# Performance work log

Measured on AMD Instinct MI355X. Metric: run time of the kernel, lower is better.

## Reference

```python
"""Hybrid chunk-causal streaming-encoder layer (DEPTH layers, post-norm DeepNorm, adaLN conditioning).

Inputs:
  x (BATCH, SEQ, D_MODEL) float32 residual stream; c (BATCH, D_MODEL) float32 conditioning vector;
  per-layer parameters stacked on a leading DEPTH axis.
Output: (BATCH, SEQ, D_MODEL).

Per layer:
  token-mixing sub-layer: h = adaLN(LN(x), c); ONE combined input projection whose columns are partitioned into
    [diff-attn q | k | v | gMLP u | gMLP v]; head group B = differential attention (8 heads, NoPE, block-causal
    chunk mask, swept over 128-query blocks); head group A = chunked gMLP spatial gating (8 channel groups, 128x128
    position-mixing matrix per group, chunk-causal mask inside each 128 block); outputs concatenated -> ONE output
    projection; x <- LN(alpha*x + gate*mix).
  channel sub-layer: squared-ReLU MLP on adaLN(LN(x), c); x <- LN(alpha*x + gate*mlp).
"""
import math
import jax, jax.numpy as jnp
from jax import lax

D_MODEL = 2048
BATCH = 4
SEQ = 4096
DEPTH = 1

CHUNK = 64
MIX_WIDTH = D_MODEL
ATTN_WIDTH = MIX_WIDTH // 2
GMLP_WIDTH = MIX_WIDTH - ATTN_WIDTH
DIFF_HEAD_DIM = 64
DIFF_HEADS = ATTN_WIDTH // (2 * DIFF_HEAD_DIM)
Q_BLOCK = 128
GMLP_BLOCK = 128
GMLP_GROUPS = 8
GMLP_GROUP_DIM = GMLP_WIDTH // GMLP_GROUPS
IN_WIDTH = 3 * ATTN_WIDTH + 2 * GMLP_WIDTH
D_FF = 4 * D_MODEL
N_MOD = 6
DEEPNORM_ALPHA = (2.0 * DEPTH) ** 0.25
DEEPNORM_BETA = (8.0 * DEPTH) ** -0.25
LN_EPS = 1e-5


def _ln(x):
    """Parameter-free LayerNorm over the last axis, float32 statistics."""
    xf = x.astype(jnp.float32)
    mu = jnp.mean(xf, axis=-1, keepdims=True)
    var = jnp.mean(jnp.square(xf - mu), axis=-1, keepdims=True)
    return (xf - mu) * lax.rsqrt(var + LN_EPS)


def _rms(x):
    xf = x.astype(jnp.float32)
    return xf * lax.rsqrt(jnp.mean(jnp.square(xf), axis=-1, keepdims=True) + LN_EPS)


def diff_attention(q, k, v, lam, subln_g, lambda_init):
    """Differential attention, NoPE, block-causal chunk mask.
    q, k: (B, S, H, 2, Dh); v: (B, S, H, 2*Dh); lam: scalar. Returns (B, S, H*2*Dh)."""
    b, s, h, _, dh = q.shape
    nblk = s // Q_BLOCK
    scale = dh ** -0.5
    kf = k.astype(jnp.float32)
    vf = v.astype(jnp.float32)
    k_chunk = jnp.arange(s) // CHUNK
    qb = q.astype(jnp.float32).reshape(b, nblk, Q_BLOCK, h, 2, dh).transpose(1, 0, 2, 3, 4, 5)
    neg = jnp.finfo(jnp.float32).min

    def one_block(args):
        q_blk, i = args
        q_chunk = (i * Q_BLOCK + jnp.arange(Q_BLOCK)) // CHUNK
        mask = k_chunk[None, :] <= q_chunk[:, None]
        sc = jnp.einsum('bqhcd,bkhcd->bhcqk', q_blk, kf) * scale
        p = jax.nn.softmax(jnp.where(mask, sc, neg), axis=-1)
        w = p[:, :, 0] - lam * p[:, :, 1]
        return jnp.einsum('bhqk,bkhe->bqhe', w, vf)

    out = lax.map(one_block, (qb, jnp.arange(nblk)))
    out = out.transpose(1, 0, 2, 3, 4).reshape(b, s, h, 2 * dh)
    out = _rms(out) * subln_g * (1.0 - lambda_init)
    return out.reshape(b, s, h * 2 * dh)


def gmlp_spatial_gate(u, vg, ln_g, ln_b, ws, bs):
    """Chunked gMLP spatial gating: u * (W_s v + b) within 128-position blocks.
    u, vg: (B, S, G, dg); ln_g, ln_b: (G, dg); ws: (G, T, T); bs: (G, T). Returns (B, S, G*dg)."""
    b, s, g, dg = u.shape
    nb = s // GMLP_BLOCK
    vn = _ln(vg) * ln_g + ln_b
    vb = vn.reshape(b, nb, GMLP_BLOCK, g, dg)
    pos = jnp.arange(GMLP_BLOCK)
    mask = (pos[:, None] // CHUNK) >= (pos[None, :] // CHUNK)
    wm = jnp.where(mask[None], ws.astype(jnp.float32), 0.0)
    mixed = jnp.einsum('gts,bnsgd->bntgd', wm, vb) + bs.T.astype(jnp.float32)[None, None, :, :, None]
    return (u.astype(jnp.float32) * mixed.reshape(b, s, g, dg)).reshape(b, s, g * dg)


def setup_inputs(seed: int = 0) -> dict:
    key = jax.random.key(seed)
    ks = jax.random.split(key, 24)
    f32 = jnp.float32
    n = lambda k, shape, s: jax.random.normal(k, shape, f32) * s
    L = DEPTH
    return {
        "x": jax.random.normal(ks[0], (BATCH, SEQ, D_MODEL), f32),
        "c": jax.random.normal(ks[1], (BATCH, D_MODEL), f32),
        "w_ada": n(ks[2], (L, D_MODEL, N_MOD * D_MODEL), 0.1 * D_MODEL ** -0.5),
        "b_ada": n(ks[3], (L, N_MOD * D_MODEL), 0.01),
        "w_in": n(ks[4], (L, D_MODEL, IN_WIDTH), D_MODEL ** -0.5),
        "lambda_q1": n(ks[5], (L, DIFF_HEAD_DIM), 0.1),
        "lambda_k1": n(ks[6], (L, DIFF_HEAD_DIM), 0.1),
        "lambda_q2": n(ks[7], (L, DIFF_HEAD_DIM), 0.1),
        "lambda_k2": n(ks[8], (L, DIFF_HEAD_DIM), 0.1),
        "subln_g": 1.0 + n(ks[9], (L, 2 * DIFF_HEAD_DIM), 0.02),
        "gmlp_ln_g": 1.0 + n(ks[10], (L, GMLP_GROUPS, GMLP_GROUP_DIM), 0.02),
        "gmlp_ln_b": n(ks[11], (L, GMLP_GROUPS, GMLP_GROUP_DIM), 0.02),
        "gmlp_ws": n(ks[12], (L, GMLP_GROUPS, GMLP_BLOCK, GMLP_BLOCK), GMLP_BLOCK ** -0.5),
        "gmlp_bs": 1.0 + n(ks[13], (L, GMLP_GROUPS, GMLP_BLOCK), 0.02),
        "w_out": n(ks[14], (L, MIX_WIDTH, D_MODEL), DEEPNORM_BETA * MIX_WIDTH ** -0.5),
        "ln1_g": 1.0 + n(ks[15], (L, D_MODEL), 0.02),
        "ln1_b": n(ks[16], (L, D_MODEL), 0.02),
        "w_ff1": n(ks[17], (L, D_MODEL, D_FF), D_MODEL ** -0.5),
        "w_ff2": n(ks[18], (L, D_FF, D_MODEL), DEEPNORM_BETA * D_FF ** -0.5),
        "ln2_g": 1.0 + n(ks[19], (L, D_MODEL), 0.02),
        "ln2_b": n(ks[20], (L, D_MODEL), 0.02),
    }


def reference(x, c, w_ada, b_ada, w_in, lambda_q1, lambda_k1, lambda_q2, lambda_k2, subln_g,
              gmlp_ln_g, gmlp_ln_b, gmlp_ws, gmlp_bs, w_out, ln1_g, ln1_b, w_ff1, w_ff2, ln2_g, ln2_b):
    b, s, d = x.shape
    out_dtype = x.dtype
    h_stream = x.astype(jnp.float32)
    c_act = jax.nn.silu(c.astype(jnp.float32))
    for l in range(DEPTH):
        mod = (c_act @ w_ada[l] + b_ada[l]).reshape(b, N_MOD, d)
        sh1, sc1, g1, sh2, sc2, g2 = [mod[:, i][:, None, :] for i in range(N_MOD)]

        a_in = _ln(h_stream) * (1.0 + sc1) + sh1
        proj = a_in @ w_in[l]
        q, k, v, u, vg = jnp.split(proj, [ATTN_WIDTH, 2 * ATTN_WIDTH, 3 * ATTN_WIDTH,
                                          3 * ATTN_WIDTH + GMLP_WIDTH], axis=-1)
        q = q.reshape(b, s, DIFF_HEADS, 2, DIFF_HEAD_DIM)
        k = k.reshape(b, s, DIFF_HEADS, 2, DIFF_HEAD_DIM)
        v = v.reshape(b, s, DIFF_HEADS, 2 * DIFF_HEAD_DIM)
        lambda_init = 0.8 - 0.6 * math.exp(-0.3 * l)
        lam = (jnp.exp(jnp.sum(lambda_q1[l] * lambda_k1[l]))
               - jnp.exp(jnp.sum(lambda_q2[l] * lambda_k2[l])) + lambda_init)
        attn_out = diff_attention(q, k, v, lam, subln_g[l], lambda_init)

        u = jax.nn.gelu(u).reshape(b, s, GMLP_GROUPS, GMLP_GROUP_DIM)
        vg = jax.nn.gelu(vg).reshape(b, s, GMLP_GROUPS, GMLP_GROUP_DIM)
        gmlp_out = gmlp_spatial_gate(u, vg, gmlp_ln_g[l], gmlp_ln_b[l], gmlp_ws[l], gmlp_bs[l])

        mix = jnp.concatenate([attn_out, gmlp_out], axis=-1) @ w_out[l]
        h_stream = _ln(DEEPNORM_ALPHA * h_stream + (1.0 + g1) * mix) * ln1_g[l] + ln1_b[l]

        m_in = _ln(h_stream) * (1.0 + sc2) + sh2
        ff = jnp.square(jax.nn.relu(m_in @ w_ff1[l])) @ w_ff2[l]
        h_stream = _ln(DEEPNORM_ALPHA * h_stream + (1.0 + g2) * ff) * ln2_g[l] + ln2_b[l]
    return h_stream.astype(out_dtype)
```

## Files before the change

### kernel.hip

```cpp
#include <hip/hip_runtime.h>
#include <hip/hip_bf16.h>
#include <cstdio>
#include <cstdint>
#include <cmath>
__device__ __forceinline__ int fresh_tid() { int t = threadIdx.x; asm volatile("" : "+v"(t)); return t; }
namespace pg8 {
#define PG8_LAS __attribute__((address_space(3)))
typedef unsigned short bf16_t;
typedef short bf16x8 __attribute__((ext_vector_type(8)));
typedef float f32x4 __attribute__((ext_vector_type(4)));
typedef unsigned u32x4 __attribute__((ext_vector_type(4)));
constexpr int BM = 256, BK = 64, HALF = 128, HTB = HALF * BK * 2  , STAGE_BYTES = 8 * HTB, NXCD = 8, WGM = 8;

__host__ __device__ __forceinline__ int lds_byte(int r, int c) { const int st = (r >> 4) * 2 + (c >> 5), rr = r & 15, cc = c & 31, ob = rr * 64 + cc * 2; return st * 1024 + (ob ^ (((ob >> 9) & 1) << 5)); }
__host__ __device__ __forceinline__ void stage_rc(int b, int& R, int& C) { const int st = b / 1024, sb = b % 1024, swz = sb ^ (((sb >> 9) & 1) << 5); R = (st >> 1) * 16 + swz / 64; C = (st & 1) * 32 + (swz % 64) / 2; }
__host__ __device__ __forceinline__ int perm32(int rho) { const int n = rho >> 4, i = rho & 15; return 8 * (i >> 2) + 4 * n + (i & 3); }

struct Unit { int pm, pn; };
struct Gemm { const bf16_t* A; const bf16_t* Bt; int M, N, K; };

struct StaticOrder {
    int nM, nN, nwg, G, c;
    __host__ __device__ void init(int M, int N, int G_, int c_) { nM = M / BM; nN = N / BM; nwg = nM * nN; G = G_; c = c_; }
    __host__ __device__ bool next(int i, Unit& u) const {
// ... 356 lines not shown
#define ENDW(tt) do { if ((tt) + 3 < NT) { WAIT_BAR(4); } else if ((tt) + 2 < NT) { WAIT_BAR(2); } else { WAIT_BAR(0); } } while (0)
    int t = 1;
    for (; t + 5 < NT; t += 2) {
        STEP(pB0, pB1, pA0, pA1, t, true, true, true, false);     WAIT_BAR(4); RESC(); ROT();
        STEP(pA0, pA1, pB0, pB1, t + 1, true, true, true, false); WAIT_BAR(4); RESC(); ROT();
    }
    for (; t + 1 < NT; t += 2) {
        STEP(pB0, pB1, pA0, pA1, t, (t + 3 < NT), (t + 1 < NT), (t + 1 < NT), false);       ENDW(t);     RESC(); ROT();
        STEP(pA0, pA1, pB0, pB1, t + 1, (t + 4 < NT), (t + 2 < NT), (t + 2 < NT), false);   ENDW(t + 1); RESC(); ROT();
    }
    STEP(pB0, pB1, pA0, pA1, NT - 1, false, false, false, true); RESC();
    { float sacc = 0.f;
#pragma unroll
      for (int r = 0; r < 16; ++r) sacc += pB0[r] + pB1[r];
      l_reg += sacc;
      pw0 = (u32x4){PKW(pB0, 0), PKW(pB0, 2), PKW(pB0, 4), PKW(pB0, 6)}; pw1 = (u32x4){PKW(pB0, 8), PKW(pB0, 10), PKW(pB0, 12), PKW(pB0, 14)};
      pw2 = (u32x4){PKW(pB1, 0), PKW(pB1, 2), PKW(pB1, 4), PKW(pB1, 6)}; pw3 = (u32x4){PKW(pB1, 8), PKW(pB1, 10), PKW(pB1, 12), PKW(pB1, 14)};
      const lds_cptr vp_ = vp0 + sl_cur;
#pragma unroll
      for (int d0 = 0; d0 < 4; ++d0) {
          VRD(0, 4 * d0); VRD(1, 4 * d0 + 1); VRD(2, 4 * d0 + 2); VRD(3, 4 * d0 + 3);
          o[d0] = MIX_MFMA(PAF(0), VFR(0), o[d0]); o[d0] = MIX_MFMA(PAF(1), VFR(1), o[d0]); o[d0] = MIX_MFMA(PAF(2), VFR(2), o[d0]); o[d0] = MIX_MFMA(PAF(3), VFR(3), o[d0]); } }
#undef DMA_K
#undef DMA_V
#undef ROT
#undef WAIT_BAR
#undef KRD1
#undef RESC
#undef PKW
#undef PAF
#undef VFR
#undef VRD
#undef GAPA
#undef GAPB
#undef EX
#undef STEP
#undef ENDW
    asm volatile("s_waitcnt vmcnt(0) lgkmcnt(0)\n\ts_barrier" ::: "memory");
    { auto rr = __builtin_amdgcn_permlane32_swap(__float_as_uint(l_reg), __float_as_uint(l_reg), false, false); l_reg = __uint_as_float(rr[0]) + __uint_as_float(rr[1]); }
    if (hi == 0) wsf[32 + r32] = l_reg;
    asm volatile("s_waitcnt lgkmcnt(0)" ::: "memory");
    LAS float* stg = (LAS float*)lds;
#pragma unroll
    for (int r = 0; r < 16; ++r) { const int row = 32 * g + crow(r, hi); const float rl = __builtin_amdgcn_rcpf(wsf[32 + crow(r, hi)]);
#pragma unroll
        for (int d0 = 0; d0 < 4; ++d0) { const int e = 32 * d0 + r32; stg[((c * 128 + row) * 32 + ((e >> 2) ^ (row & 7))) * 4 + (e & 3)] = o[d0][r] * rl; } }
    asm volatile("s_waitcnt lgkmcnt(0)\n\ts_barrier" ::: "memory");
    {
        const int row = tid >> 2, qd = tid & 3;
        f32x4 a[8]; float ss = 0.f;
#pragma unroll
        for (int i = 0; i < 8; ++i) { const int ph = (row * 32 + ((8 * qd + i) ^ (row & 7))) * 4;
            const f32x4 v0 = *(const LAS f32x4*)(stg + ph), v1 = *(const LAS f32x4*)(stg + 128 * 128 + ph);
            a[i] = v0 - v1 * lam; ss += (a[i][0] * a[i][0] + a[i][1] * a[i][1]) + (a[i][2] * a[i][2] + a[i][3] * a[i][3]); }
        ss += __shfl_xor(ss, 1); ss += __shfl_xor(ss, 2);
        const float rs = 0.8f / sqrtf(ss * (1.0f / 128.0f) + 1e-5f);
        bf16* op = MIXO + (rowbase + q0 + row) * MIXP + h * 128 + 32 * qd;
        const float* gp = subg + 32 * qd;
#pragma unroll
        for (int i = 0; i < 8; i += 2) { const f32x4 g0 = *(const f32x4*)(gp + 4 * i), g1 = *(const f32x4*)(gp + 4 * i + 4);
            const f32x4 x0 = a[i] * g0 * rs, x1 = a[i + 1] * g1 * rs;
            u32x4 w; w.x = cvtpk(x0[0], x0[1]); w.y = cvtpk(x0[2], x0[3]); w.z = cvtpk(x1[0], x1[1]); w.w = cvtpk(x1[2], x1[3]);
            *(u32x4*)(op + 4 * i) = w; }
    }
    asm volatile("s_waitcnt lgkmcnt(0)\n\ts_barrier" ::: "memory");
}

constexpr int G_WM = 0, G_WMP = 136, G_VN = 36864;
__device__ __forceinline__ void gmlp_load_wm(const float* ws_g, LAS unsigned char* lds) {
    const int tid = fresh_tid(), t = tid >> 2, s0 = (tid & 3) * 32;
#pragma unroll
    for (int i = 0; i < 4; ++i) { const f32x4 a = *(const f32x4*)(ws_g + t * 128 + s0 + 8 * i), b = *(const f32x4*)(ws_g + t * 128 + s0 + 8 * i + 4);
        const bool keep = (t >> 6) >= ((s0 + 8 * i) >> 6);
        u32x4 w; w.x = cvtpk(a[0], a[1]); w.y = cvtpk(a[2], a[3]); w.z = cvtpk(b[0], b[1]); w.w = cvtpk(b[2], b[3]);
        if (!keep) w = (u32x4){0u, 0u, 0u, 0u};
        *(LAS u32x4*)(lds + G_WM + (t * G_WMP + s0 + 8 * i) * 2) = w; }
}
__device__ __forceinline__ void gmlp_item(int b, int nb, int g, const bf16* P, bf16* MIXO, LAS unsigned char* lds, const float* lng, const float* lnb, const float* bsg) {
    const int tid = fresh_tid(), lane = tid & 63, r32 = lane & 31, hi = lane >> 5; const int wid = __builtin_amdgcn_readfirstlane(tid >> 6);
    const long rowbase = (long)b * SEQ + nb * 128;
    {
        const int s = tid >> 2, qd = tid & 3;
        const bf16* vp = P + (rowbase + s) * PITCH + COL_G + g * 128 + qd * 32;
        float v[32]; float sum = 0.f;
#pragma unroll
        for (int i = 0; i < 4; ++i) { const u32x4 w = *(const u32x4*)(vp + 8 * i);
#pragma unroll
            for (int j = 0; j < 4; ++j) { v[8 * i + 2 * j] = __uint_as_float(w[j] << 16); v[8 * i + 2 * j + 1] = __uint_as_float(w[j] & 0xffff0000u); } }
#pragma unroll
        for (int i = 0; i < 32; ++i) sum += v[i];
        sum += __shfl_xor(sum, 1); sum += __shfl_xor(sum, 2);
        const float mean = sum * (1.0f / 128.0f); float sq = 0.f;
#pragma unroll
        for (int i = 0; i < 32; ++i) { v[i] -= mean; sq += v[i] * v[i]; }
        sq += __shfl_xor(sq, 1); sq += __shfl_xor(sq, 2);
        const float rstd = 1.0f / sqrtf(sq * (1.0f / 128.0f) + 1e-5f);
        const float* gg = lng + g * 128 + qd * 32; const float* gb = lnb + g * 128 + qd * 32;
        LAS unsigned char* dst = lds + G_VN + ((qd * 8 + (s >> 4)) * 16 + (s & 15)) * 64;
#pragma unroll
        for (int i = 0; i < 4; ++i) { float y[8];
#pragma unroll
            for (int j = 0; j < 8; ++j) y[j] = v[8 * i + j] * rstd * gg[8 * i + j] + gb[8 * i + j];
            u32x4 w; w.x = cvtpk(y[0], y[1]); w.y = cvtpk(y[2], y[3]); w.z = cvtpk(y[4], y[5]); w.w = cvtpk(y[6], y[7]);
            *(LAS u32x4*)(dst + 16 * i) = w; }
    }
    asm volatile("s_waitcnt lgkmcnt(0)" ::: "memory"); __builtin_amdgcn_s_barrier(); asm volatile("" ::: "memory");
    const int tm = wid >> 1;
    const lds_cptr ap = (lds_cptr)lds + G_WM + ((32 * tm + r32) * G_WMP + 8 * hi) * 2;
    const lds_cptr vb = (lds_cptr)lds + G_VN + (8 * hi + ((lane & 15) >> 2)) * 64 + ((lane >> 4) & 1) * 32 + (lane & 3) * 8;
#pragma unroll
    for (int dd = 0; dd < 2; ++dd) { const int dn = (wid & 1) * 2 + dd;
        f32x16 acc = f32x16{};
#pragma unroll
        for (int ks = 0; ks < 8; ++ks) {
            const bf16x8 af = *(const LAS bf16x8*)(ap + ks * 32);
            const s16x4 lo = vtr(vb + (dn * 8 + ks) * 1024), hh = vtr(vb + (dn * 8 + ks) * 1024 + 256);
            const bf16x8 vf = (bf16x8){lo[0], lo[1], lo[2], lo[3], hh[0], hh[1], hh[2], hh[3]};
            acc = MIX_MFMA(af, vf, acc); }
        const int d = 32 * dn + r32;
#pragma unroll
        for (int r = 0; r < 16; ++r) { const int t = 32 * tm + crow(r, hi);
            const float uu = bf2f(P[(rowbase + t) * PITCH + COL_U + g * 128 + d]);
            const float val = uu * (acc[r] + bsg[g * 128 + t]);
            MIXO[(rowbase + t) * MIXP + 1024 + g * 128 + d] = (bf16)(cvtpk(val, val) & 0xffffu); }
    }
    asm volatile("s_waitcnt lgkmcnt(0)" ::: "memory"); __builtin_amdgcn_s_barrier(); asm volatile("" ::: "memory");
}
}

constexpr int NWAVES = 8;
constexpr int BATCH = 4, SEQ = 4096, D = 2048, M = BATCH * SEQ, INW = 5120, FF = 8192, NMOD = 6;
constexpr float LN_EPS = 1e-5f;
constexpr float DN_ALPHA = 1.189207115002721f;
constexpr size_t MiB = 1u << 20;
constexpr size_t WS_CTL = 0, CTL_ZERO_BYTES = 64 * 1024;
constexpr size_t WS_MOD = 1 * MiB;
constexpr size_t WS_WIN = 2 * MiB, WS_WOUT = 22 * MiB, WS_W1 = 30 * MiB, WS_W2 = 62 * MiB;
constexpr size_t WS_XN = 94 * MiB;
constexpr size_t WS_PROJ = 158 * MiB;
constexpr size_t WS_MIX = 318 * MiB;
constexpr size_t WS_HID = 158 * MiB;
constexpr size_t WS_END = 414 * MiB;
static_assert(WS_WIN + (size_t)INW * D * 2 <= WS_WOUT && WS_WOUT + (size_t)D * D * 2 <= WS_W1 && WS_W1 + (size_t)FF * D * 2 <= WS_W2 && WS_W2 + (size_t)D * FF * 2 <= WS_XN &&
              WS_XN + (size_t)M * D * 2 <= WS_PROJ && WS_PROJ + (size_t)M * INW * 2 <= WS_MIX && WS_MIX + (size_t)M * D * 2 <= WS_END && WS_HID + (size_t)M * FF * 2 <= WS_END, "d_ws map");
constexpr int CW_BAR = 4096;
constexpr int RING_OFF = 0, RING_BYTES = 131072;
constexpr int LDSCTL_OFF = RING_BYTES, MISC_OFF = LDSCTL_OFF + 320;
constexpr int WSF_OFF = RING_BYTES + 1024;
constexpr int LDS_BYTES = 147456;
static_assert(MISC_OFF + 128 <= WSF_OFF && WSF_OFF + 2048 <= LDS_BYTES, "LDS map");

typedef unsigned short bf16;
typedef unsigned v4u __attribute__((ext_vector_type(4)));
typedef float f32x4 __attribute__((ext_vector_type(4)));
typedef GAS unsigned gu32;
#define RLX_AGENT __ATOMIC_RELAXED, __HIP_MEMORY_SCOPE_AGENT
#define LDS_WAIT() asm volatile("s_waitcnt lgkmcnt(0)" ::: "memory")
#define VM_WAIT() asm volatile("s_waitcnt vmcnt(0)" ::: "memory")
__device__ __forceinline__ unsigned pk2(float lo, float hi) { return pg8::cvt_pk_bf16(lo, hi); }

#define XB_TMO      128
#define XB_XCNT(j)  (256  + 64 * (j))
#define XB_XSUB(j)  (1280 + 64 * (j))
#define XB_XGEN(j)  (2304 + 64 * (j))
#define XB_TOP      3328
#define XB_TOPGEN   3392
#define XCD_BAR_WORDS 3456
#define XB_SPIN_CAP (1u << 18)

__device__ __forceinline__ unsigned xb_ld(unsigned* p)              { return __hip_atomic_load(p, __ATOMIC_RELAXED, __HIP_MEMORY_SCOPE_AGENT); }
__device__ __forceinline__ unsigned xb_add(unsigned* p, unsigned v) { return __hip_atomic_fetch_add(p, v, __ATOMIC_RELAXED, __HIP_MEMORY_SCOPE_AGENT); }
__device__ __forceinline__ unsigned xb_xcc_id() { return (unsigned)__builtin_amdgcn_s_getreg((3 << 11) | 20) & 0xFu; }
#define XB_SPIN(cond, bar) do { unsigned _sp = 0; while (cond) { __builtin_amdgcn_s_sleep(1); \
    if ((++_sp & 255u) == 0u) { if (xb_ld(&(bar)[XB_TMO])) break; if (_sp > XB_SPIN_CAP) { atomicAdd(&(bar)[XB_TMO], 1u); break; } } } } while (0)

struct XcdBarrier {
    unsigned* bar; unsigned x;
    volatile LAS unsigned* st;
};

__device__ __forceinline__ XcdBarrier xcd_barrier_post(unsigned* bar, volatile LAS unsigned* st) {
    XcdBarrier b; b.bar = bar; b.x = xb_xcc_id(); b.st = st;
    if (threadIdx.x == 0) (void)xb_add(&bar[XB_XCNT(b.x)], 1u);
    return b;
}
__device__ __forceinline__ void xcd_barrier_complete(unsigned* bar, unsigned x, unsigned& nloc, unsigned& nx) {
    const unsigned G = gridDim.x * gridDim.y * gridDim.z;
    unsigned sum, cnt, mine, sp = 0u;
    for (;;) {
        sum = 0u; cnt = 0u; mine = 0u;
#pragma unroll
        for (unsigned j = 0; j < 16; ++j) { const unsigned c = xb_ld(&bar[XB_XCNT(j)]); sum += c; cnt += (c > 0u) ? 1u : 0u; mine = (j == x) ? c : mine; }
        if (sum == G) break;
        __builtin_amdgcn_s_sleep(1);
        if ((++sp & 255u) == 0u) { if (xb_ld(&bar[XB_TMO])) break; if (sp > XB_SPIN_CAP) { atomicAdd(&bar[XB_TMO], 1u); break; } }
    }
    nloc = mine > 0u ? mine : 1u; nx = cnt > 0u ? cnt : 1u;
}

__device__ __forceinline__ void xcd_barrier(const XcdBarrier& b) {
    asm volatile("s_waitcnt vmcnt(0)" ::: "memory");
    __syncthreads();
    if (threadIdx.x == 0) {
        unsigned* bar = b.bar;
        __builtin_amdgcn_s_waitcnt(0);
        unsigned nloc = b.st[0], nx = b.st[1];
        if (nloc == 0u) { xcd_barrier_complete(bar, b.x, nloc, nx); b.st[0] = nloc; b.st[1] = nx; }
        const unsigned old = xb_add(&bar[XB_XSUB(b.x)], 1u);
        const unsigned gen = old / nloc;
        if (old + 1u == (gen + 1u) * nloc) {
            __builtin_amdgcn_fence(__ATOMIC_RELEASE, "agent");
            asm volatile("s_waitcnt vmcnt(0)" ::: "memory");
            const unsigned og = xb_add(&bar[XB_TOP], 1u);
            const unsigned tg = og / nx;
            if (og + 1u == (tg + 1u) * nx) xb_add(&bar[XB_TOPGEN], 1u);
            else XB_SPIN(xb_ld(&bar[XB_TOPGEN]) == tg, bar);
            __builtin_amdgcn_fence(__ATOMIC_ACQUIRE, "agent");
            xb_add(&bar[XB_XGEN(b.x)], 1u);
            asm volatile("s_waitcnt vmcnt(0)" ::: "memory");
        } else {
            XB_SPIN(xb_ld(&bar[XB_XGEN(b.x)]) == gen, bar);
            __builtin_amdgcn_fence(__ATOMIC_ACQUIRE, "agent");
            asm volatile("s_waitcnt vmcnt(0)" ::: "memory");
        }
    }
    __syncthreads();
}

struct Frame {
    LAS unsigned char* lds;
    volatile LAS unsigned* MISC;
    gu32* ctl;
    int tid, lane, wave;
    int vcu, G;
    __device__ __forceinline__ void refresh() { tid = fresh_tid(); lane = tid & 63; wave = __builtin_amdgcn_readfirstlane(tid >> 6); }
};
__device__ __forceinline__ float wave_sum(float v) {
#pragma unroll
    for (int o = 1; o < 64; o <<= 1) v += __shfl_xor(v, o);
    return v;
}
__device__ __forceinline__ void p0_transpose_item(const float* W, int K, int N, bf16* WT, LAS float* scr, int item, int lane) {
    const int nblk = N / 32, kb = item / nblk, nb = item % nblk, k0 = 64 * kb, n0 = 32 * nb;
#pragma unroll 8
    for (int i = 0; i < 32; ++i) { const int kk = 2 * i + (lane >> 5); scr[kk * 33 + (lane & 31)] = W[(size_t)(k0 + kk) * N + n0 + (lane & 31)]; }
    LDS_WAIT(); asm volatile("" ::: "memory");
    const int c = lane & 7;
#pragma unroll
    for (int j = 0; j < 4; ++j) { const int n = (lane >> 3) + 8 * j; const LAS float* s = scr + (8 * c) * 33 + n;
        v4u o; o.x = pk2(s[0 * 33], s[1 * 33]); o.y = pk2(s[2 * 33], s[3 * 33]); o.z = pk2(s[4 * 33], s[5 * 33]); o.w = pk2(s[6 * 33], s[7 * 33]);
        *(GAS v4u*)(WT + (size_t)(n0 + n) * K + k0 + 8 * c) = o; }
    LDS_WAIT(); asm volatile("" ::: "memory");
}
__device__ __forceinline__ void p0_mod(Frame& F, const float* cvec, const float* w_ada, const float* b_ada, float* mod) {
    LAS float* sc = (LAS float*)(F.lds + RING_OFF);
    LAS float* red = (LAS float*)(F.lds + RING_OFF + 32768);
    for (int i = F.tid; i < BATCH * D; i += NWAVES * 64) { const float v = cvec[i]; sc[i] = v / (1.0f + __expf(-v)); }
    LDS_WAIT(); __syncthreads();
    const int col = blockIdx.x * 64 + F.lane, kbase = F.wave * 256;
    const float* wp = w_ada + (size_t)kbase * (NMOD * D) + col;
    float a0 = 0.f, a1 = 0.f, a2 = 0.f, a3 = 0.f;
#pragma unroll 16
    for (int k = 0; k < 256; ++k) { const float w = wp[(size_t)k * (NMOD * D)];
        a0 += sc[kbase + k] * w; a1 += sc[D + kbase + k] * w; a2 += sc[2 * D + kbase + k] * w; a3 += sc[3 * D + kbase + k] * w; }
    red[(F.wave * 4 + 0) * 64 + F.lane] = a0; red[(F.wave * 4 + 1) * 64 + F.lane] = a1; red[(F.wave * 4 + 2) * 64 + F.lane] = a2; red[(F.wave * 4 + 3) * 64 + F.lane] = a3;
    LDS_WAIT(); __syncthreads();
    if (F.tid < 256) { const int b = F.tid >> 6, l = F.tid & 63; float s = 0.f;
#pragma unroll
        for (int w = 0; w < 8; ++w) s += red[(w * 4 + b) * 64 + l];
        mod[(size_t)b * (NMOD * D) + blockIdx.x * 64 + l] = s + b_ada[blockIdx.x * 64 + l]; }
    LDS_WAIT(); __syncthreads();
}
struct RowStats { float mean, rstd; };
__device__ __forceinline__ RowStats row_stats(f32x4 (&v)[8]) {
    float s = 0.f;
#pragma unroll
    for (int j = 0; j < 8; ++j) s += (v[j].x + v[j].y) + (v[j].z + v[j].w);
    const float mean = wave_sum(s) * (1.f / D); float s2 = 0.f;
#pragma unroll
    for (int j = 0; j < 8; ++j) { const f32x4 d = v[j] - mean; s2 += (d.x * d.x + d.y * d.y) + (d.z * d.z + d.w * d.w); }
    RowStats r; r.mean = mean; r.rstd = 1.f / sqrtf(wave_sum(s2) * (1.f / D) + LN_EPS); return r;
}
__device__ __forceinline__ void p1_xn(Frame& F, const float* x, const float* mod, bf16* XN) {
    const int gw = F.vcu * NWAVES + F.wave, NGW = F.G * NWAVES;
    for (int m = gw; m < M; m += NGW) {
        const GAS f32x4* xr = (const GAS f32x4*)(x + (size_t)m * D) + F.lane;
        const float* mb = mod + (size_t)(m >> 12) * (NMOD * D);
        f32x4 v[8];
#pragma unroll
        for (int j = 0; j < 8; ++j) v[j] = xr[64 * j];
        const RowStats st = row_stats(v);
        GAS unsigned long long* o8 = (GAS unsigned long long*)(XN + (size_t)m * D) + F.lane;
#pragma unroll
        for (int j = 0; j < 8; ++j) { const f32x4 sh = *((const f32x4*)(mb + 0 * D) + F.lane + 64 * j), sc = *((const f32x4*)(mb + 1 * D) + F.lane + 64 * j);
            const f32x4 y = (v[j] - st.mean) * st.rstd * (sc + 1.0f) + sh;
            o8[64 * j] = (unsigned long long)pk2(y.x, y.y) | ((unsigned long long)pk2(y.z, y.w) << 32); }
    }
}
__device__ __forceinline__ void add_bf16x4(f32x4& v, unsigned long long w, float alpha) {
    const unsigned lo = (unsigned)w, hi = (unsigned)(w >> 32);
    v.x = v.x * alpha + __uint_as_float(lo << 16); v.y = v.y * alpha + __uint_as_float(lo & 0xffff0000u);
    v.z = v.z * alpha + __uint_as_float(hi << 16); v.w = v.w * alpha + __uint_as_float(hi & 0xffff0000u);
}
__device__ __forceinline__ void p5_ln(Frame& F, const float* X, const bf16* G, float* H, const float* lg, const float* lb, const float* mod, bf16* XN) {
    const int gw = F.vcu * NWAVES + F.wave, NGW = F.G * NWAVES;
    for (int m = gw; m < M; m += NGW) {
        const GAS f32x4* xr = (const GAS f32x4*)(X + (size_t)m * D) + F.lane;
        const GAS unsigned long long* gr = (const GAS unsigned long long*)(G + (size_t)m * D) + F.lane;
        GAS f32x4* hr = (GAS f32x4*)(H + (size_t)m * D) + F.lane;
        const float* mb = mod + (size_t)(m >> 12) * (NMOD * D);
        f32x4 v[8]; unsigned long long gq[8];
#pragma unroll
        for (int j = 0; j < 8; ++j) { v[j] = xr[64 * j]; gq[j] = gr[64 * j]; }
#pragma unroll
        for (int j = 0; j < 8; ++j) add_bf16x4(v[j], gq[j], DN_ALPHA);
        const RowStats st = row_stats(v);
#pragma unroll
        for (int j = 0; j < 8; ++j) { const f32x4 g = *((const f32x4*)lg + F.lane + 64 * j), b = *((const f32x4*)lb + F.lane + 64 * j);
            v[j] = (v[j] - st.mean) * st.rstd * g + b; hr[64 * j] = v[j]; }
        const RowStats s2 = row_stats(v);
        GAS unsigned long long* o8 = (GAS unsigned long long*)(XN + (size_t)m * D) + F.lane;
#pragma unroll
        for (int j = 0; j < 8; ++j) { const f32x4 sh = *((const f32x4*)(mb + 3 * D) + F.lane + 64 * j), sc = *((const f32x4*)(mb + 4 * D) + F.lane + 64 * j);
            const f32x4 y = (v[j] - s2.mean) * s2.rstd * (sc + 1.0f) + sh;
            o8[64 * j] = (unsigned long long)pk2(y.x, y.y) | ((unsigned long long)pk2(y.z, y.w) << 32); }
    }
}
__device__ __forceinline__ void p8_ln(Frame& F, float* H, const bf16* G, const float* lg, const float* lb) {
    const int gw = F.vcu * NWAVES + F.wave, NGW = F.G * NWAVES;
    for (int m = gw; m < M; m += NGW) {
        GAS f32x4* yr = (GAS f32x4*)(H + (size_t)m * D) + F.lane;
        const GAS unsigned long long* gr = (const GAS unsigned long long*)(G + (size_t)m * D) + F.lane;
        f32x4 v[8]; unsigned long long gq[8];
#pragma unroll
        for (int j = 0; j < 8; ++j) { v[j] = yr[64 * j]; gq[j] = gr[64 * j]; }
#pragma unroll
        for (int j = 0; j < 8; ++j) add_bf16x4(v[j], gq[j], DN_ALPHA);
        const RowStats st = row_stats(v);
#pragma unroll
        for (int j = 0; j < 8; ++j) { const f32x4 g = *((const f32x4*)lg + F.lane + 64 * j), b = *((const f32x4*)lb + F.lane + 64 * j);
            yr[64 * j] = (v[j] - st.mean) * st.rstd * g + b; }
    }
}

#define REP_P0 1
#define REP_P1 1
#define REP_P2 1
#define REP_P3A 1
#define REP_P3G 1
#define REP_P4 1
#define REP_P6 1
#define REP_P7X 0
constexpr size_t WS_SCRATCH = 414 * MiB;
struct Args { const float* in[21]; float* out; unsigned char* ws; };
__global__ void __launch_bounds__(NWAVES * 64, 2) fwd_megakernel(Args args) {
    extern __shared__ __attribute__((aligned(16))) unsigned char lds[];
    Frame F;
    F.lds = (LAS unsigned char*)lds;
    F.MISC = (volatile LAS unsigned*)(F.lds + MISC_OFF);
    F.refresh();
    F.G = gridDim.x; { const int bx = blockIdx.x; F.vcu = (F.G % 8 == 0) ? (bx % 8) * (F.G / 8) + bx / 8 : bx; }
    unsigned char* ws = args.ws;
    F.ctl = (gu32*)(ws + WS_CTL);
    const float* x = args.in[0]; const float* cvec = args.in[1]; const float* w_ada = args.in[2]; const float* b_ada = args.in[3]; const float* w_in = args.in[4];
    const float* lq1 = args.in[5]; const float* lk1 = args.in[6]; const float* lq2 = args.in[7]; const float* lk2 = args.in[8]; const float* subg = args.in[9];
    const float* gln_g = args.in[10]; const float* gln_b = args.in[11]; const float* g_ws = args.in[12]; const float* g_bs = args.in[13]; const float* w_out = args.in[14];
    const float* ln1_g = args.in[15]; const float* ln1_b = args.in[16]; const float* w_ff1 = args.in[17]; const float* w_ff2 = args.in[18]; const float* ln2_g = args.in[19]; const float* ln2_b = args.in[20];
    float* out = args.out;
    float* MOD = (float*)(ws + WS_MOD);
    bf16* Win_t = (bf16*)(ws + WS_WIN); bf16* Wout_t = (bf16*)(ws + WS_WOUT); bf16* W1_t = (bf16*)(ws + WS_W1); bf16* W2_t = (bf16*)(ws + WS_W2);
    bf16* XN = (bf16*)(ws + WS_XN); bf16* PROJ = (bf16*)(ws + WS_PROJ); bf16* MIXB = (bf16*)(ws + WS_MIX); bf16* HID = (bf16*)(ws + WS_HID);
    bf16* GMIX = (bf16*)(ws + WS_PROJ);
    for (int u = F.tid; u < (LDS_BYTES - LDSCTL_OFF) / 4; u += NWAVES * 64) ((LAS unsigned*)(F.lds + LDSCTL_OFF))[u] = 0u;
    __syncthreads();
    XcdBarrier bar = xcd_barrier_post((unsigned*)(F.ctl + CW_BAR), F.MISC + 8);
#define GRID_BAR() xcd_barrier(bar)

    for (int rep = 0; rep < REP_P0; ++rep) {
        if (blockIdx.x < (NMOD * D) / 64) p0_mod(F, cvec, w_ada, b_ada, MOD);
        F.refresh();
        LAS float* scr = (LAS float*)(F.lds + RING_OFF + F.wave * 16384);
        const int gw = F.vcu * NWAVES + F.wave, NGW = F.G * NWAVES;
        constexpr int I_IN = (D / 64) * (INW / 32), I_O = (D / 64) * (D / 32), I_1 = (D / 64) * (FF / 32), I_2 = (FF / 64) * (D / 32);
        constexpr int NITEMS = I_IN + I_O + I_1 + I_2;
        for (int it = gw; it < NITEMS; it += NGW) {
            int r = it;
            if (r < I_IN) { p0_transpose_item(w_in, D, INW, Win_t, scr, r, F.lane); continue; } r -= I_IN;
            if (r < I_O) { p0_transpose_item(w_out, D, D, Wout_t, scr, r, F.lane); continue; } r -= I_O;
            if (r < I_1) { p0_transpose_item(w_ff1, D, FF, W1_t, scr, r, F.lane); continue; } r -= I_1;
            p0_transpose_item(w_ff2, FF, D, W2_t, scr, r, F.lane);
        }
        GRID_BAR();
    }
    for (int rep = 0; rep < REP_P1; ++rep) { F.refresh(); p1_xn(F, x, MOD, XN);
    GRID_BAR(); }
    for (int rep = 0; rep < REP_P2; ++rep) {
        pg8::Gemm g{XN, Win_t, M, INW, D}; pg8::StaticOrder S; S.init(M, INW, F.G, (int)blockIdx.x);
        pg8::EpiProj E{PROJ, INW};
        pg8::gemm_phase<pg8::EpiProj, pg8::StaticOrder, true, true>(F.lds + RING_OFF, g, S, E);
        GRID_BAR();
    }
    {
        F.refresh();
        float lam;
        { const float a = lq1[F.lane] * lk1[F.lane], b = lq2[F.lane] * lk2[F.lane];
          lam = __expf(wave_sum(a)) - __expf(wave_sum(b)) + 0.2f; }
        LAS float* wsf = (LAS float*)(F.lds + WSF_OFF);
        const int bh = F.vcu >> 3, s = F.vcu & 7;
        for (int rep = 0; rep < REP_P3A; ++rep)
        for (int i = 0; i < 4; ++i) { const int qb = (i == 0) ? s : (i == 1) ? 15 - s : (i == 2) ? 16 + s : 31 - s;
            mix::attn_unit(bh >> 3, bh & 7, qb, PROJ, MIXB, F.lds + RING_OFF, wsf, lam, subg); }
        const int gg = F.vcu >> 5;
        for (int rep = 0; rep < REP_P3G; ++rep) {
        mix::gmlp_load_wm(g_ws + (size_t)gg * 128 * 128, F.lds + RING_OFF);
        for (int i = 0; i < 4; ++i) { const int idx = (F.vcu & 31) * 4 + i;
            mix::gmlp_item(idx >> 5, idx & 31, gg, PROJ, MIXB, F.lds + RING_OFF, gln_g, gln_b, g_bs); } }
        GRID_BAR();
    }
    for (int rep = 0; rep < REP_P4; ++rep) {
        pg8::Gemm g{MIXB, Wout_t, M, D, D}; pg8::StaticOrder S; S.init(M, D, F.G, (int)blockIdx.x);
        pg8::EpiGate E{GMIX, D, MOD + 2 * D, NMOD * D};
        pg8::gemm_phase<pg8::EpiGate, pg8::StaticOrder, true, true>(F.lds + RING_OFF, g, S, E);
        GRID_BAR();
    }
    F.refresh(); p5_ln(F, x, GMIX, out, ln1_g, ln1_b, MOD, XN);
    GRID_BAR();
    for (int rep = 0; rep < REP_P6; ++rep) {
        pg8::Gemm g{XN, W1_t, M, FF, D}; pg8::StaticOrder S; S.init(M, FF, F.G, (int)blockIdx.x);
        pg8::EpiRelu2 E{HID, FF};
        pg8::gemm_phase<pg8::EpiRelu2, pg8::StaticOrder, true, true>(F.lds + RING_OFF, g, S, E);
        GRID_BAR();
    }
    for (int rep = 0; rep < REP_P7X; ++rep) {
        pg8::Gemm g{HID, W2_t, M, D, FF}; pg8::StaticOrder S; S.init(M, D, F.G, (int)blockIdx.x);
        pg8::EpiRelu2 E{(bf16*)(ws + WS_SCRATCH), D};
        pg8::gemm_phase<pg8::EpiRelu2, pg8::StaticOrder, true, true>(F.lds + RING_OFF, g, S, E);
        GRID_BAR();
    }
    {
        pg8::Gemm g{HID, W2_t, M, D, FF}; pg8::StaticOrder S; S.init(M, D, F.G, (int)blockIdx.x);
        pg8::EpiGate E{XN, D, MOD + 5 * D, NMOD * D};
        pg8::gemm_phase<pg8::EpiGate, pg8::StaticOrder, true, true>(F.lds + RING_OFF, g, S, E);
        GRID_BAR();
    }
    F.refresh(); p8_ln(F, out, XN, ln2_g, ln2_b);
#undef GRID_BAR
}

extern "C" void kernel_launch(void* const* d_in, const int* in_sizes, int n_in, void* d_out, int out_size, void* d_ws, size_t ws_size, hipStream_t stream) {
    static int grid = 0;
    if (grid == 0) {
        if (n_in != 21 || in_sizes[0] != M * D || out_size != M * D || ws_size < WS_END + 64 * MiB) { fprintf(stderr, "kernel_launch: built for 21 inputs, x and out of %d floats, >= %zu bytes of workspace; got n_in %d, in0 %d, out %d, ws %zu; nothing launched\n", M * D, (size_t)WS_END, n_in, n_in > 0 ? in_sizes[0] : -1, out_size, ws_size); grid = -1; return; }
        int dev = 0, cus = 0, per_cu = 0;
        if (hipGetDevice(&dev) != hipSuccess || hipDeviceGetAttribute(&cus, hipDeviceAttributeMultiprocessorCount, dev) != hipSuccess) { fprintf(stderr, "kernel_launch: hipGetDevice / hipDeviceGetAttribute failed\n"); grid = -1; return; }
        if (hipFuncSetAttribute((const void*)fwd_megakernel, hipFuncAttributeMaxDynamicSharedMemorySize, LDS_BYTES) != hipSuccess) { fprintf(stderr, "kernel_launch: hipFuncSetAttribute failed\n"); grid = -1; return; }
        if (hipOccupancyMaxActiveBlocksPerMultiprocessor(&per_cu, (const void*)fwd_megakernel, NWAVES * 64, LDS_BYTES) != hipSuccess || per_cu < 1)
            fprintf(stderr, "kernel_launch: note: the occupancy query reports %d workgroups per CU\n", per_cu);
        (void)hipGetLastError();
        grid = cus;
        if (grid != 256) fprintf(stderr, "kernel_launch: launching %d workgroups (built for 256 CUs)\n", grid);
    }
    if (grid < 0) return;
    if (hipMemsetAsync((char*)d_ws + WS_CTL, 0, CTL_ZERO_BYTES, stream) != hipSuccess) { fprintf(stderr, "kernel_launch: hipMemsetAsync of the control words failed\n"); return; }
    Args a{};
    for (int i = 0; i < 21; ++i) a.in[i] = (const float*)d_in[i];
    a.out = (float*)d_out; a.ws = (unsigned char*)d_ws;
    hipLaunchKernelGGL(fwd_megakernel, dim3(grid), dim3(NWAVES * 64), LDS_BYTES, stream, a);
    const hipError_t le = hipPeekAtLastError();
    if (le != hipSuccess) fprintf(stderr, "kernel_launch: launch failed: %s (grid %d x %d threads, %d B LDS)\n", hipGetErrorName(le), grid, NWAVES * 64, LDS_BYTES);
}
```

Measured before the change: 1.837 ms.

## Store intermediate residual in bf16 scratch and rebalance weight-transpose work

```diff
diff --git a/kernel.hip b/kernel.hip
--- a/kernel.hip
+++ b/kernel.hip
@@ -682,12 +682,12 @@
     v.x = v.x * alpha + __uint_as_float(lo << 16); v.y = v.y * alpha + __uint_as_float(lo & 0xffff0000u);
     v.z = v.z * alpha + __uint_as_float(hi << 16); v.w = v.w * alpha + __uint_as_float(hi & 0xffff0000u);
 }
-__device__ __forceinline__ void p5_ln(Frame& F, const float* X, const bf16* G, float* H, const float* lg, const float* lb, const float* mod, bf16* XN) {
+__device__ __forceinline__ void p5_ln(Frame& F, const float* X, const bf16* G, bf16* H, const float* lg, const float* lb, const float* mod, bf16* XN) {
     const int gw = F.vcu * NWAVES + F.wave, NGW = F.G * NWAVES;
     for (int m = gw; m < M; m += NGW) {
         const GAS f32x4* xr = (const GAS f32x4*)(X + (size_t)m * D) + F.lane;
         const GAS unsigned long long* gr = (const GAS unsigned long long*)(G + (size_t)m * D) + F.lane;
-        GAS f32x4* hr = (GAS f32x4*)(H + (size_t)m * D) + F.lane;
+        GAS unsigned long long* hr = (GAS unsigned long long*)(H + (size_t)m * D) + F.lane;
         const float* mb = mod + (size_t)(m >> 12) * (NMOD * D);
         f32x4 v[8]; unsigned long long gq[8];
 #pragma unroll
@@ -697,7 +697,7 @@
         const RowStats st = row_stats(v);
 #pragma unroll
         for (int j = 0; j < 8; ++j) { const f32x4 g = *((const f32x4*)lg + F.lane + 64 * j), b = *((const f32x4*)lb + F.lane + 64 * j);
-            v[j] = (v[j] - st.mean) * st.rstd * g + b; hr[64 * j] = v[j]; }
+            v[j] = (v[j] - st.mean) * st.rstd * g + b; hr[64 * j] = (unsigned long long)pk2(v[j].x, v[j].y) | ((unsigned long long)pk2(v[j].z, v[j].w) << 32); }
         const RowStats s2 = row_stats(v);
         GAS unsigned long long* o8 = (GAS unsigned long long*)(XN + (size_t)m * D) + F.lane;
 #pragma unroll
@@ -706,16 +706,17 @@
             o8[64 * j] = (unsigned long long)pk2(y.x, y.y) | ((unsigned long long)pk2(y.z, y.w) << 32); }
     }
 }
-__device__ __forceinline__ void p8_ln(Frame& F, float* H, const bf16* G, const float* lg, const float* lb) {
+__device__ __forceinline__ void p8_ln(Frame& F, const bf16* H, const bf16* G, float* OUT, const float* lg, const float* lb) {
     const int gw = F.vcu * NWAVES + F.wave, NGW = F.G * NWAVES;
     for (int m = gw; m < M; m += NGW) {
-        GAS f32x4* yr = (GAS f32x4*)(H + (size_t)m * D) + F.lane;
+        GAS f32x4* yr = (GAS f32x4*)(OUT + (size_t)m * D) + F.lane;
+        const GAS unsigned long long* hr = (const GAS unsigned long long*)(H + (size_t)m * D) + F.lane;
         const GAS unsigned long long* gr = (const GAS unsigned long long*)(G + (size_t)m * D) + F.lane;
-        f32x4 v[8]; unsigned long long gq[8];
-#pragma unroll
-        for (int j = 0; j < 8; ++j) { v[j] = yr[64 * j]; gq[j] = gr[64 * j]; }
-#pragma unroll
-        for (int j = 0; j < 8; ++j) add_bf16x4(v[j], gq[j], DN_ALPHA);
+        f32x4 v[8]; unsigned long long hq[8], gq[8];
+#pragma unroll
+        for (int j = 0; j < 8; ++j) { hq[j] = hr[64 * j]; gq[j] = gr[64 * j]; }
+#pragma unroll
+        for (int j = 0; j < 8; ++j) { v[j] = (f32x4){0.f, 0.f, 0.f, 0.f}; add_bf16x4(v[j], hq[j], 1.0f); add_bf16x4(v[j], gq[j], DN_ALPHA); }
         const RowStats st = row_stats(v);
 #pragma unroll
         for (int j = 0; j < 8; ++j) { const f32x4 g = *((const f32x4*)lg + F.lane + 64 * j), b = *((const f32x4*)lb + F.lane + 64 * j);
@@ -750,6 +751,7 @@
     float* MOD = (float*)(ws + WS_MOD);
     bf16* Win_t = (bf16*)(ws + WS_WIN); bf16* Wout_t = (bf16*)(ws + WS_WOUT); bf16* W1_t = (bf16*)(ws + WS_W1); bf16* W2_t = (bf16*)(ws + WS_W2);
     bf16* XN = (bf16*)(ws + WS_XN); bf16* PROJ = (bf16*)(ws + WS_PROJ); bf16* MIXB = (bf16*)(ws + WS_MIX); bf16* HID = (bf16*)(ws + WS_HID);
+    bf16* H1B = (bf16*)(ws + WS_SCRATCH);
     bf16* GMIX = (bf16*)(ws + WS_PROJ);
     for (int u = F.tid; u < (LDS_BYTES - LDSCTL_OFF) / 4; u += NWAVES * 64) ((LAS unsigned*)(F.lds + LDSCTL_OFF))[u] = 0u;
     __syncthreads();
@@ -763,12 +765,19 @@
         const int gw = F.vcu * NWAVES + F.wave, NGW = F.G * NWAVES;
         constexpr int I_IN = (D / 64) * (INW / 32), I_O = (D / 64) * (D / 32), I_1 = (D / 64) * (FF / 32), I_2 = (FF / 64) * (D / 32);
         constexpr int NITEMS = I_IN + I_O + I_1 + I_2;
-        for (int it = gw; it < NITEMS; it += NGW) {
-            int r = it;
-            if (r < I_IN) { p0_transpose_item(w_in, D, INW, Win_t, scr, r, F.lane); continue; } r -= I_IN;
-            if (r < I_O) { p0_transpose_item(w_out, D, D, Wout_t, scr, r, F.lane); continue; } r -= I_O;
-            if (r < I_1) { p0_transpose_item(w_ff1, D, FF, W1_t, scr, r, F.lane); continue; } r -= I_1;
-            p0_transpose_item(w_ff2, FF, D, W2_t, scr, r, F.lane);
+        constexpr int NMODWG = (NMOD * D) / 64, N1 = (256 - NMODWG) * NWAVES * 5;
+        const bool free_wg = (int)blockIdx.x >= NMODWG;
+        const int nm = ((int)blockIdx.x - NMODWG) * NWAVES + F.wave, NNM = ((int)F.G - NMODWG) * NWAVES;
+        for (int pass = 0; pass < 2; ++pass) {
+            if (pass == 0 && !free_wg) continue;
+            const int it0 = pass == 0 ? nm : N1 + gw, it1 = pass == 0 ? N1 : NITEMS, step = pass == 0 ? NNM : NGW;
+            for (int it = it0; it < it1; it += step) {
+                int r = it;
+                if (r < I_IN) { p0_transpose_item(w_in, D, INW, Win_t, scr, r, F.lane); continue; } r -= I_IN;
+                if (r < I_O) { p0_transpose_item(w_out, D, D, Wout_t, scr, r, F.lane); continue; } r -= I_O;
+                if (r < I_1) { p0_transpose_item(w_ff1, D, FF, W1_t, scr, r, F.lane); continue; } r -= I_1;
+                p0_transpose_item(w_ff2, FF, D, W2_t, scr, r, F.lane);
+            }
         }
         GRID_BAR();
     }
@@ -803,7 +812,7 @@
         pg8::gemm_phase<pg8::EpiGate, pg8::StaticOrder, true, true>(F.lds + RING_OFF, g, S, E);
         GRID_BAR();
     }
-    F.refresh(); p5_ln(F, x, GMIX, out, ln1_g, ln1_b, MOD, XN);
+    F.refresh(); p5_ln(F, x, GMIX, H1B, ln1_g, ln1_b, MOD, XN);
     GRID_BAR();
     for (int rep = 0; rep < REP_P6; ++rep) {
         pg8::Gemm g{XN, W1_t, M, FF, D}; pg8::StaticOrder S; S.init(M, FF, F.G, (int)blockIdx.x);
@@ -823,7 +832,7 @@
         pg8::gemm_phase<pg8::EpiGate, pg8::StaticOrder, true, true>(F.lds + RING_OFF, g, S, E);
         GRID_BAR();
     }
-    F.refresh(); p8_ln(F, out, XN, ln2_g, ln2_b);
+    F.refresh(); p8_ln(F, H1B, XN, out, ln2_g, ln2_b);
 #undef GRID_BAR
 }
 
```

Measured after the change: 1.823 ms. About the same (-0.8%).
